# Performance work log

Measured on AMD Instinct MI355X. Metric: run time of the kernel, lower is better.

Reference implementation:

```python
import math
import jax, jax.numpy as jnp
from jax import lax

D_MODEL = 1024
BATCH = 8
SEQ = 8192
DEPTH = 2

GRID_W = 64
CTX_LEN = 256
MIX_WIDTH = D_MODEL
F_WIDTH = D_MODEL // 4
F_GROUPS = 4
F_GROUP_DIM = F_WIDTH // F_GROUPS
ATT_WIDTH = D_MODEL // 2
ATT_HEADS = 4
V_DIM = ATT_WIDTH // ATT_HEADS
QK_DIM = V_DIM // 2
ATT_SCALE = QK_DIM ** -0.5
Q_BLOCK = 128
ROPE_HALF = QK_DIM // 2
ROPE_FREQS = ROPE_HALF // 2
ROPE_BASE = 10000.0
LRU_WIDTH = D_MODEL // 4
LRU_BLOCKS = 4
LRU_BLOCK_DIM = LRU_WIDTH // LRU_BLOCKS
LRU_C = 8.0
CONV_W = 4
CONV_LEFT = (CONV_W - 1) // 2
Q_OFF = F_WIDTH
K_OFF = Q_OFF + ATT_HEADS * 2 * QK_DIM
V_OFF = K_OFF + ATT_HEADS * 2 * QK_DIM
Y_OFF = V_OFF + ATT_WIDTH
R_OFF = Y_OFF + LRU_WIDTH
IN_WIDTH = R_OFF + LRU_WIDTH
N_GROUPS = 4
EXPERTS_PER_GROUP = 8
N_EXPERTS = N_GROUPS * EXPERTS_PER_GROUP
TOP_K = 2
D_EXPERT = D_MODEL // 2
MOE_BLOCK = 256
N_MOD = 6
EPS = 1e-6


def _rms(x, g):
    xf = x.astype(jnp.float32)
    y = xf * lax.rsqrt(jnp.mean(xf * xf, axis=-1, keepdims=True) + EPS)
    return (y * g.astype(jnp.float32)).astype(x.dtype)


def _modulation(cond, w, b):
    m = jax.nn.silu(cond) @ w + b
    return [m[:, None, i * D_MODEL:(i + 1) * D_MODEL] for i in range(N_MOD)]


def _adaln(x, g, shift, scale):
    return _rms(x, g) * (1 + scale) + shift


def _fourier_mix(u):
    B, T, _ = u.shape
    z = u.astype(jnp.float32).reshape(B, T, F_GROUPS, F_GROUP_DIM)
    y = jnp.fft.fft2(z, axes=(1, 3), norm='ortho').real
    return y.reshape(B, T, F_WIDTH).astype(u.dtype)


def _rope_axis(x, ang):
    cos = jnp.cos(ang)[None, :, None, None, :]
    sin = jnp.sin(ang)[None, :, None, None, :]
    x1, x2 = x[..., :ROPE_FREQS], x[..., ROPE_FREQS:]
    return jnp.concatenate([x1 * cos - x2 * sin, x2 * cos + x1 * sin], axis=-1)


def _rope2d(x, ang_row, ang_col):
    y = jnp.concatenate([_rope_axis(x[..., :ROPE_HALF], ang_row),
                         _rope_axis(x[..., ROPE_HALF:], ang_col)], axis=-1)
    return y.astype(x.dtype)


def _diff_attend(q, k, v, lam):
    s = jnp.einsum('bqhmd,bkhmd->bhmqk', q, k).astype(jnp.float32) * ATT_SCALE
    p = jax.nn.softmax(s, axis=-1)
    a = p[:, :, 0] - lam * p[:, :, 1]
    return jnp.einsum('bhqk,bkhd->bqhd', a.astype(v.dtype), v)


def _diff_head_out(o, subln_g, lam_init):
    B, T = o.shape[0], o.shape[1]
    return (_rms(o, subln_g) * (1 - lam_init)).reshape(B, T, ATT_WIDTH)


def _dwconv_centred(x, w, b):
    T = x.shape[1]
    xp = jnp.pad(x, ((0, 0), (CONV_LEFT, CONV_W - 1 - CONV_LEFT), (0, 0)))
    out = b
    for k in range(CONV_W):
        out = out + xp[:, k:k + T] * w[k]
    return out


def _rglru_coeffs(xr, w_a, b_a, w_x, b_x, lam):
    B, T, _ = xr.shape
    xg = xr.reshape(B, T, LRU_BLOCKS, LRU_BLOCK_DIM)
    r = jax.nn.sigmoid(jnp.einsum('btgi,gio->btgo', xg, w_a).reshape(B, T, LRU_WIDTH) + b_a)
    i = jax.nn.sigmoid(jnp.einsum('btgi,gio->btgo', xg, w_x).reshape(B, T, LRU_WIDTH) + b_x)
    log_a = -LRU_C * r.astype(jnp.float32) * jax.nn.softplus(-lam.astype(jnp.float32))
    a = jnp.exp(log_a)
    bt = jnp.sqrt(-jnp.expm1(2.0 * log_a)) * (i * xr).astype(jnp.float32)
    return a, bt


def _scan_combine(left, right):
    a_l, b_l = left
    a_r, b_r = right
    return a_l * a_r, a_r * b_l + b_r


def _linear_scan(a, b, h0, reverse):
    if h0 is not None:
        idx = -1 if reverse else 0
        b = b.at[:, idx].add(a[:, idx] * h0)
    _, h = lax.associative_scan(_scan_combine, (a, b), reverse=reverse, axis=1)
    return h


def _mixer(hx, hc, p, lam_init, need_ctx):
    B, S, _ = hx.shape
    ux = hx @ p['w_in']
    uc = hc @ p['w_in']

    def split_qkv(u):
        T = u.shape[1]
        q = _rms(u[..., Q_OFF:K_OFF].reshape(B, T, ATT_HEADS, 2, QK_DIM), p['q_norm_g'])
        k = _rms(u[..., K_OFF:V_OFF].reshape(B, T, ATT_HEADS, 2, QK_DIM), p['k_norm_g'])
        v = u[..., V_OFF:Y_OFF].reshape(B, T, ATT_HEADS, V_DIM)
        return q, k, v

    qx, kx, vx = split_qkv(ux)
    qc, kc, vc = split_qkv(uc)
    rows_n = S // GRID_W
    row = jnp.repeat(jnp.arange(rows_n, dtype=jnp.float32), GRID_W)
    col = jnp.tile(jnp.arange(GRID_W, dtype=jnp.float32), rows_n)
    freqs = ROPE_BASE ** (-jnp.arange(ROPE_FREQS, dtype=jnp.float32) / ROPE_FREQS)
    ang_r = row[:, None] * freqs
    ang_c = col[:, None] * freqs
    qx = _rope2d(qx, ang_r, ang_c)
    kx = _rope2d(kx, ang_r, ang_c)
    lam = (jnp.exp(jnp.sum(p['lq1'] * p['lk1']).astype(jnp.float32))
           - jnp.exp(jnp.sum(p['lq2'] * p['lk2']).astype(jnp.float32)) + lam_init)
    k_all = jnp.concatenate([kc, kx], axis=1)
    v_all = jnp.concatenate([vc, vx], axis=1)
    nb = S // Q_BLOCK
    qb = qx.reshape(B, nb, Q_BLOCK, ATT_HEADS, 2, QK_DIM).transpose(1, 0, 2, 3, 4, 5)
    ob = lax.map(lambda qq: _diff_attend(qq, k_all, v_all, lam), qb)
    att_x = _diff_head_out(ob.transpose(1, 0, 2, 3, 4).reshape(B, S, ATT_HEADS, V_DIM),
                           p['subln_g'], lam_init)

    def coeffs(xr, d):
        return _rglru_coeffs(xr, p['gate_a_w'][d], p['gate_a_b'][d], p['gate_x_w'][d],
                             p['gate_x_b'][d], p['lru_lambda'][d])

    xr_c = _dwconv_centred(uc[..., R_OFF:], p['conv_w'], p['conv_b'])
    xr_x = _dwconv_centred(ux[..., R_OFF:], p['conv_w'], p['conv_b'])
    a, bt = coeffs(xr_c, 0)
    hc_f = _linear_scan(a, bt, None, False)
    a, bt = coeffs(xr_c, 1)
    hc_b = _linear_scan(a, bt, None, True)
    a, bt = coeffs(xr_x, 0)
    hx_f = _linear_scan(a, bt, hc_f[:, -1], False)
    a, bt = coeffs(xr_x, 1)
    hx_b = _linear_scan(a, bt, hc_b[:, 0], True)
    rec_x = (jax.nn.gelu(ux[..., Y_OFF:R_OFF]).astype(jnp.float32) * (hx_f + hx_b)).astype(hx.dtype)

    y_x = jnp.concatenate([_fourier_mix(ux[..., :F_WIDTH]), att_x, rec_x], axis=-1) @ p['w_out']
    if not need_ctx:
        return y_x, None
    att_c = _diff_head_out(_diff_attend(qc, kc, vc, lam), p['subln_g'], lam_init)
    rec_c = (jax.nn.gelu(uc[..., Y_OFF:R_OFF]).astype(jnp.float32) * (hc_f + hc_b)).astype(hc.dtype)
    y_c = jnp.concatenate([_fourier_mix(uc[..., :F_WIDTH]), att_c, rec_c], axis=-1) @ p['w_out']
    return y_x, y_c


def _hier_moe(xt, w_group, b_group, w_router, b_router, w1, w3, w2):
    N, D = xt.shape
    gp = jax.nn.softmax((xt @ w_group).astype(jnp.float32) + b_group, axis=-1)
    g_idx = jnp.argmax(gp, axis=-1).astype(jnp.int32)
    p_g = jnp.take_along_axis(gp, g_idx[:, None], axis=1)
    el = (xt @ w_router).astype(jnp.float32) + b_router
    cols = g_idx[:, None] * EXPERTS_PER_GROUP + jnp.arange(EXPERTS_PER_GROUP, dtype=jnp.int32)[None]
    el_g = jnp.take_along_axis(el, cols, axis=1)
    top_v, top_i = lax.top_k(el_g, TOP_K)
    wts = jax.nn.softmax(top_v, axis=-1) * p_g
    eid = g_idx[:, None] * EXPERTS_PER_GROUP + top_i.astype(jnp.int32)

    A = N * TOP_K
    eid_f = eid.reshape(A)
    tok_f = jnp.repeat(jnp.arange(N, dtype=jnp.int32), TOP_K)
    w_f = wts.reshape(A)
    order = jnp.argsort(eid_f)
    se, st, sw = eid_f[order], tok_f[order], w_f[order]
    counts = jnp.zeros((N_EXPERTS,), jnp.int32).at[eid_f].add(1)
    starts = jnp.cumsum(counts) - counts
    padded = (counts + MOE_BLOCK - 1) // MOE_BLOCK * MOE_BLOCK
    pends = jnp.cumsum(padded)
    pstarts = pends - padded
    dest = pstarts[se] + jnp.arange(A, dtype=jnp.int32) - starts[se]
    n_blocks = -(-A // MOE_BLOCK) + N_EXPERTS
    P = n_blocks * MOE_BLOCK
    slot_tok = jnp.full((P,), N, jnp.int32).at[dest].set(st)
    slot_w = jnp.zeros((P,), jnp.float32).at[dest].set(sw)
    block_exp = jnp.minimum(jnp.searchsorted(pends, jnp.arange(n_blocks, dtype=jnp.int32) * MOE_BLOCK,
                                             side='right'), N_EXPERTS - 1).astype(jnp.int32)
    xpad = jnp.concatenate([xt, jnp.zeros((1, D), xt.dtype)], axis=0)

    def body(acc, blk):
        e, toks, ws = blk
        xb = xpad[toks]
        hb = jax.nn.silu(xb @ w1[e]) * (xb @ w3[e])
        yb = (hb @ w2[e]) * ws[:, None].astype(xb.dtype)
        return acc.at[toks].add(yb), None

    acc, _ = lax.scan(body, jnp.zeros((N + 1, D), xt.dtype),
                      (block_exp, slot_tok.reshape(n_blocks, MOE_BLOCK), slot_w.reshape(n_blocks, MOE_BLOCK)))
    return acc[:N]


def setup_inputs(seed: int = 0) -> dict:
    key = jax.random.key(seed)
    ks = jax.random.split(key, 32)
    L, D = DEPTH, D_MODEL

    def nrm(k, shape, s):
        return jax.random.normal(k, shape, jnp.float32) * s

    u = jax.random.uniform(ks[22], (L, 2, LRU_WIDTH), jnp.float32, minval=0.9, maxval=0.999)
    s_lru = u ** (1.0 / LRU_C)
    return {
        'x': nrm(ks[0], (BATCH, SEQ, D), 1.0),
        'c': nrm(ks[1], (BATCH, D), 1.0),
        'ctx': nrm(ks[2], (BATCH, CTX_LEN, D), 1.0),
        'c_ctx': nrm(ks[3], (D,), 1.0),
        'w_mod': nrm(ks[4], (L, D, N_MOD * D), 0.5 * D ** -0.5),
        'b_mod': nrm(ks[5], (L, N_MOD * D), 0.01),
        'norm1_g': 1.0 + nrm(ks[6], (L, D), 0.02),
        'norm2_g': 1.0 + nrm(ks[7], (L, D), 0.02),
        'w_in': nrm(ks[8], (L, D, IN_WIDTH), D ** -0.5),
        'q_norm_g': 1.0 + nrm(ks[9], (L, QK_DIM), 0.02),
        'k_norm_g': 1.0 + nrm(ks[10], (L, QK_DIM), 0.02),
        'lambda_q1': nrm(ks[11], (L, QK_DIM), 0.1),
        'lambda_k1': nrm(ks[12], (L, QK_DIM), 0.1),
        'lambda_q2': nrm(ks[13], (L, QK_DIM), 0.1),
        'lambda_k2': nrm(ks[14], (L, QK_DIM), 0.1),
        'subln_g': 1.0 + nrm(ks[15], (L, V_DIM), 0.02),
        'conv_w': nrm(ks[16], (L, CONV_W, LRU_WIDTH), CONV_W ** -0.5),
        'conv_b': nrm(ks[17], (L, LRU_WIDTH), 0.01),
        'gate_a_w': nrm(ks[18], (L, 2, LRU_BLOCKS, LRU_BLOCK_DIM, LRU_BLOCK_DIM), LRU_BLOCK_DIM ** -0.5),
        'gate_a_b': nrm(ks[19], (L, 2, LRU_WIDTH), 0.01),
        'gate_x_w': nrm(ks[20], (L, 2, LRU_BLOCKS, LRU_BLOCK_DIM, LRU_BLOCK_DIM), LRU_BLOCK_DIM ** -0.5),
        'gate_x_b': nrm(ks[21], (L, 2, LRU_WIDTH), 0.01),
        'lru_lambda': jnp.log(s_lru) - jnp.log1p(-s_lru),
        'w_out': nrm(ks[23], (L, MIX_WIDTH, D), MIX_WIDTH ** -0.5),
        'w_group': nrm(ks[24], (L, D, N_GROUPS), D ** -0.5),
        'b_group': nrm(ks[25], (L, N_GROUPS), 0.01),
# ... rest of the reference not shown
```

## Files before the change

### kernel.hip

```cpp
#include <hip/hip_runtime.h>
#include <hip/hip_cooperative_groups.h>
#include <cstdio>
namespace cg = cooperative_groups;

typedef _Float16 half_t;
typedef _Float16 h8 __attribute__((ext_vector_type(8)));
typedef _Float16 h4 __attribute__((ext_vector_type(4)));
typedef __fp16 fp16x2 __attribute__((ext_vector_type(2)));
typedef unsigned u4 __attribute__((ext_vector_type(4)));
typedef float f4 __attribute__((ext_vector_type(4)));
typedef float f16v __attribute__((ext_vector_type(16)));
#define DI __device__ __forceinline__
__device__ __forceinline__ int tid_opaque() { int t = threadIdx.x; asm volatile("" : "+v"(t)); return t; }
#define TIDX tid_opaque()

constexpr int D = 1024, NB_ = 8, SEQ = 8192, CL = 256;
constexpr int TC = NB_ * CL;
constexpr int TX = NB_ * SEQ;
constexpr int TA = TC + TX;
constexpr int KV = CL + SEQ;
constexpr int NIN = 2560;
constexpr int LCAP = 2 * TA;
constexpr float EPS = 1e-6f;

struct Params {
  const float *x, *c, *ctx, *c_ctx, *w_mod, *b_mod, *norm1_g, *norm2_g, *w_in, *q_norm_g, *k_norm_g, *lq1, *lk1, *lq2, *lk2,
      *subln_g, *conv_w, *conv_b, *gate_a_w, *gate_a_b, *gate_x_w, *gate_x_b, *lru_lambda, *w_out, *w_group, *b_group,
      *w_router, *b_router, *w1, *w3, *w2;
  float* out; char* ws;
  half_t *WtIn, *WtOut, *Wt1, *Wt3, *Wt2;
  float* mod; float2* rope; float2* tw; half_t *DA, *DB, *DC; float* consts; int* cnt; int* qctr; float* tokW; int* list;
  float* xcbuf; half_t* WrH;
  half_t *hx, *mix, *q, *kall, *vT, *QF, *gy, *rr; float2* lsum; float* lcar; half_t* GA; half_t *H, *yA;
};


constexpr size_t al256(size_t x) { return (x + 255) & ~(size_t)255; }
constexpr size_t O_WtIn = 0;
constexpr size_t O_WtOut = O_WtIn + al256((size_t)2 * NIN * 1024 * 2);
constexpr size_t O_Wt1 = O_WtOut + al256((size_t)2 * 1024 * 1024 * 2);
constexpr size_t O_Wt3 = O_Wt1 + al256((size_t)64 * 524288 * 2);
constexpr size_t O_Wt2 = O_Wt3 + al256((size_t)64 * 524288 * 2);
constexpr size_t O_mod = O_Wt2 + al256((size_t)64 * 524288 * 2);
constexpr size_t O_rope = O_mod + al256((size_t)2 * 9 * 6144 * 4);
constexpr size_t O_tw = O_rope + al256(128 * 16 * 8);
constexpr size_t O_DA = O_tw + al256(8192 * 8);
constexpr size_t O_DB = O_DA + al256(16384 * 2);
constexpr size_t O_DC = O_DB + al256(32768 * 2);
constexpr size_t O_consts = O_DC + al256(131072 * 2);
constexpr size_t O_cnt = O_consts + 256;
constexpr size_t O_qctr = O_cnt + 256;
constexpr size_t O_tokW = O_qctr + 256;
constexpr size_t O_list = O_tokW + al256((size_t)2 * TA * 4);
constexpr size_t O_xcbuf = O_list + al256((size_t)32 * LCAP * 4);
constexpr size_t O_WrT = O_xcbuf + al256((size_t)TC * D * 4);
constexpr size_t O_hx = O_WrT + al256((size_t)2 * 2 * 48 * 1024 * 2);
constexpr size_t O_mix = O_hx + al256((size_t)TA * D * 2);
constexpr size_t O_regB = O_mix + al256((size_t)TA * D * 2);
constexpr size_t O_q = O_regB;
constexpr size_t O_kall = O_q + al256((size_t)TA * 512 * 2);
constexpr size_t O_vT = O_kall + al256((size_t)NB_ * KV * 512 * 2);
constexpr size_t O_QF = O_vT + al256((size_t)NB_ * 4 * 128 * KV * 2);
constexpr size_t O_gy = O_QF + al256((size_t)TA * 512 * 2);
constexpr size_t O_rr = O_gy + al256((size_t)TA * 256 * 2);
constexpr size_t O_lsum = O_rr + al256((size_t)TA * 256 * 2);
constexpr size_t O_lcar = O_lsum + al256((size_t)16 * 132 * 256 * 8);
constexpr size_t O_GA = O_lcar + al256((size_t)16 * 132 * 256 * 4);
constexpr size_t O_mixer_end = O_GA + al256((size_t)NB_ * 64 * 256 * 256 * 2);
constexpr size_t O_H = O_regB;
constexpr size_t O_yA = O_H + al256((size_t)(2 * TA + 32 * 256) * 512 * 2);
constexpr size_t O_moe_end = O_yA + al256((size_t)2 * TA * D * 2);
constexpr size_t WS_NEED = O_mixer_end > O_moe_end ? O_mixer_end : O_moe_end;
DI void bind_ws(Params& P) {
  char* w = P.ws;
  P.WtIn = (half_t*)(w + O_WtIn); P.WtOut = (half_t*)(w + O_WtOut); P.Wt1 = (half_t*)(w + O_Wt1); P.Wt3 = (half_t*)(w + O_Wt3); P.Wt2 = (half_t*)(w + O_Wt2);
  P.mod = (float*)(w + O_mod); P.rope = (float2*)(w + O_rope); P.tw = (float2*)(w + O_tw); P.DA = (half_t*)(w + O_DA); P.DB = (half_t*)(w + O_DB); P.DC = (half_t*)(w + O_DC);
  P.consts = (float*)(w + O_consts); P.cnt = (int*)(w + O_cnt); P.qctr = (int*)(w + O_qctr); P.tokW = (float*)(w + O_tokW); P.list = (int*)(w + O_list);
  P.xcbuf = (float*)(w + O_xcbuf); P.WrH = (half_t*)(w + O_WrT); P.hx = (half_t*)(w + O_hx); P.mix = (half_t*)(w + O_mix);
  P.q = (half_t*)(w + O_q); P.kall = (half_t*)(w + O_kall); P.vT = (half_t*)(w + O_vT); P.QF = (half_t*)(w + O_QF); P.gy = (half_t*)(w + O_gy); P.rr = (half_t*)(w + O_rr);
  P.lsum = (float2*)(w + O_lsum); P.lcar = (float*)(w + O_lcar); P.GA = (half_t*)(w + O_GA); P.H = (half_t*)(w + O_H); P.yA = (half_t*)(w + O_yA);
}
DI float shx(float v, int o) { int ln = TIDX & 63; return __builtin_bit_cast(float, __builtin_amdgcn_ds_bpermute((ln ^ o) << 2, __builtin_bit_cast(int, v))); }
DI float shi(float v, int idx) { return __builtin_bit_cast(float, __builtin_amdgcn_ds_bpermute(idx << 2, __builtin_bit_cast(int, v))); }
DI float wave_sum(float v) {
#pragma unroll
  for (int o = 32; o; o >>= 1) v += shx(v, o);
  return v;
}
DI void glds16(const void* g, void* l) {
  __builtin_amdgcn_global_load_lds((const unsigned*)g, (unsigned*)l, 16, 0, 0);
}
DI void wait_vm0() { asm volatile("s_waitcnt vmcnt(0)" ::: "memory"); }
DI f4 mfma16(h8 a, h8 b, f4 c) { return __builtin_amdgcn_mfma_f32_16x16x32_f16(a, b, c, 0, 0, 0); }
DI f16v mfma32(h8 a, h8 b, f16v c) { return __builtin_amdgcn_mfma_f32_32x32x16_f16(a, b, c, 0, 0, 0); }
DI unsigned pk2(float a, float b) { fp16x2 r = __builtin_amdgcn_cvt_pkrtz(a, b); return __builtin_bit_cast(unsigned, r); }
DI float sigmoidf_(float x) { return 1.f / (1.f + __expf(-x)); }
DI float gelu_tanh(float x) {
  float u = 0.7978845608028654f * (x + 0.044715f * x * x * x);
  float e = __expf(2.f * u);
  float t = 1.f - 2.f / (e + 1.f);
  return 0.5f * x * (1.f + t);
}
DI int row_mod(int r) { return r < TC ? 8 : ((r - TC) >> 13); }

DI void transpose_tile(const float* src, int lds_, half_t* dst, int ldd, float* tile) {
  const int tid = TIDX, n = tid & 63, kq = tid >> 6;
#pragma unroll 4
  for (int i = 0; i < 16; i++) { int k = i * 4 + kq; tile[k * 65 + n] = src[(size_t)k * lds_ + n]; }
  __syncthreads();
#pragma unroll 4
  for (int i = 0; i < 16; i++) { int nn = i * 4 + kq; dst[(size_t)nn * ldd + n] = (half_t)tile[n * 65 + nn]; }
  __syncthreads();
}

DI void phase0(const Params& P, char* smem) {
  float* tile = (float*)smem;
  const int tid = TIDX;
  constexpr int NT = 26112, NF = 128, NM = 192, NX = 6;
  for (int t = blockIdx.x; t < NT + NF + NM + NX; t += gridDim.x) {
    if (t < NT) {
      const float* src; half_t* dst; int lds_, ldd;
      if (t < 1024) {
        int l = t / 512, r = t % 512, kt = r / 32, nt = r % 32;
        src = P.w_in + (size_t)l * 1024 * 2304 + (size_t)kt * 64 * 2304 + 256 + nt * 64; lds_ = 2304;
        dst = P.WtIn + (size_t)l * NIN * 1024 + (size_t)(512 + nt * 64) * 1024 + kt * 64; ldd = 1024;
      } else if (t < 1536) {
        int u = t - 1024, l = u / 256, r = u % 256, kt = r / 16, nt = r % 16;
        src = P.w_out + (size_t)l * 1048576 + (size_t)kt * 64 * 1024 + nt * 64; lds_ = 1024;
        dst = P.WtOut + (size_t)l * 1048576 + (size_t)nt * 64 * 1024 + kt * 64; ldd = 1024;
      } else if (t < 1536 + 16384) {
        int u = t - 1536; const float* w = P.w1; half_t* o = P.Wt1;
        if (u >= 8192) { u -= 8192; w = P.w3; o = P.Wt3; }
        int le = u / 128, r = u % 128, kt = r / 8, nt = r % 8;
        src = w + (size_t)le * 524288 + (size_t)kt * 64 * 512 + nt * 64; lds_ = 512;
        dst = o + (size_t)le * 524288 + (size_t)nt * 64 * 1024 + kt * 64; ldd = 1024;
// ... 76 lines not shown
          P.DC[idx] = (half_t)((part == 0 ? c : s) * 0.0625f);
        }
      } else {
        for (int idx = tid; idx < 2 * 48 * 1024; idx += 256) {
          int l = idx / 49152, r = idx % 49152, col = r >> 10, k = r & 1023;
          float w = col < 4 ? P.w_group[((size_t)l * 1024 + k) * 4 + col] : (col < 36 ? P.w_router[((size_t)l * 1024 + k) * 32 + col - 4] : 0.f);
          half_t hi = (half_t)w, lo = (half_t)(w - (float)hi);
          P.WrH[(size_t)(l * 2) * 49152 + r] = hi; P.WrH[(size_t)(l * 2 + 1) * 49152 + r] = lo;
        }
        if (tid < 2) {
          int l = tid; float s1 = 0.f, s2 = 0.f, mq = 0.f, mk = 0.f;
          for (int i = 0; i < 64; i++) {
            s1 += P.lq1[l * 64 + i] * P.lk1[l * 64 + i]; s2 += P.lq2[l * 64 + i] * P.lk2[l * 64 + i];
            mq = fmaxf(mq, fabsf(P.q_norm_g[l * 64 + i])); mk = fmaxf(mk, fabsf(P.k_norm_g[l * 64 + i]));
          }
          float lam_init = 0.8f - 0.6f * expf(-0.3f * (float)l);
          P.consts[l * 4 + 0] = expf(s1) - expf(s2) + lam_init;
          P.consts[l * 4 + 1] = 8.f * mq * mk * 1.4426950408889634f * 1.002f - 15.f;
          P.consts[l * 4 + 2] = lam_init;
        }
        if (tid < 64) P.cnt[tid] = 0;
        if (tid < 64) P.qctr[tid] = 0;
      }
    }
  }
}

DI void row1_phase(const Params& P, int combine_l, int norm_l, int r_begin) {
  const int lane = TIDX & 63, gw = blockIdx.x * 4 + (TIDX >> 6), nw = gridDim.x * 4;
  for (int r = r_begin + gw; r < TA; r += nw) {
    const int n = row_mod(r);
    float v[16];
    if (combine_l < 0) {
      const float* src = r < TC ? P.ctx + (size_t)r * D : P.x + (size_t)(r - TC) * D;
#pragma unroll
      for (int i = 0; i < 4; i++) { float4 t = *(const float4*)(src + i * 256 + lane * 4); v[i*4] = t.x; v[i*4+1] = t.y; v[i*4+2] = t.z; v[i*4+3] = t.w; }
    } else {
      float* xm = r < TC ? P.xcbuf + (size_t)r * D : P.out + (size_t)(r - TC) * D;
      const float* g2 = P.mod + (size_t)(combine_l * 9 + n) * 6144 + 5 * 1024;
      const half_t* y0 = P.yA + (size_t)(2 * r) * D; const half_t* y1 = y0 + D;
#pragma unroll
      for (int i = 0; i < 4; i++) {
        int c = i * 256 + lane * 4;
        float4 t = *(const float4*)(xm + c); float4 g = *(const float4*)(g2 + c);
        h4 a = *(const h4*)(y0 + c); h4 b = *(const h4*)(y1 + c);
        t.x += g.x * ((float)a[0] + (float)b[0]); t.y += g.y * ((float)a[1] + (float)b[1]);
        t.z += g.z * ((float)a[2] + (float)b[2]); t.w += g.w * ((float)a[3] + (float)b[3]);
        *(float4*)(xm + c) = t;
        v[i*4] = t.x; v[i*4+1] = t.y; v[i*4+2] = t.z; v[i*4+3] = t.w;
      }
    }
    if (norm_l >= 0) {
      float ss = 0.f;
#pragma unroll
      for (int i = 0; i < 16; i++) ss += v[i] * v[i];
      ss = wave_sum(ss);
      const float rstd = rsqrtf(ss * (1.f / 1024.f) + EPS);
      const float* g = P.norm1_g + norm_l * 1024;
      const float* sh = P.mod + (size_t)(norm_l * 9 + n) * 6144; const float* sc = sh + 1024;
#pragma unroll
      for (int i = 0; i < 4; i++) {
        int c = i * 256 + lane * 4;
        float4 gg = *(const float4*)(g + c), s1 = *(const float4*)(sc + c), s0 = *(const float4*)(sh + c);
        h4 o;
        o[0] = (half_t)(v[i*4] * rstd * gg.x * (1.f + s1.x) + s0.x); o[1] = (half_t)(v[i*4+1] * rstd * gg.y * (1.f + s1.y) + s0.y);
        o[2] = (half_t)(v[i*4+2] * rstd * gg.z * (1.f + s1.z) + s0.z); o[3] = (half_t)(v[i*4+3] * rstd * gg.w * (1.f + s1.w) + s0.w);
        *(h4*)(P.hx + (size_t)r * D + c) = o;
      }
    }
  }
}

DI void row2_phase(const Params& P, int l, int r_begin, char* smem) {
  const int tid = TIDX, lane = tid & 63, wave = tid >> 6, fr = lane & 15, fq = lane >> 4;
  float* lg = (float*)smem + wave * 16 * 48;
  const half_t* Whi = P.WrH + (size_t)(l * 2) * 49152; const half_t* Wlo = Whi + 49152;
  const int ngroups = (TA - r_begin) >> 4, gw = blockIdx.x * 4 + wave, nw = gridDim.x * 4;
  const float* gam = P.norm2_g + l * 1024;
#pragma unroll 1
  for (int grp = gw; grp < ngroups; grp += nw) {
    const int r0 = r_begin + grp * 16, row = r0 + fr, n = row_mod(r0);
    const float* xm = (row < TC ? P.xcbuf + (size_t)row * D : P.out + (size_t)(row - TC) * D) + fq * 8;
    float ss = 0.f;
#pragma unroll 8
    for (int kk = 0; kk < 32; kk++) {
      float4 a = *(const float4*)(xm + kk * 32), b = *(const float4*)(xm + kk * 32 + 4);
      ss += a.x * a.x + a.y * a.y + a.z * a.z + a.w * a.w + b.x * b.x + b.y * b.y + b.z * b.z + b.w * b.w;
    }
    ss += shx(ss, 16); ss += shx(ss, 32);
    const float rstd = rsqrtf(ss * (1.f / 1024.f) + EPS);
    const float* sh = P.mod + (size_t)(l * 9 + n) * 6144 + 3 * 1024 + fq * 8; const float* sc = sh + 1024;
    f4 acc[3];
#pragma unroll
    for (int i = 0; i < 3; i++) acc[i] = (f4){0.f, 0.f, 0.f, 0.f};
    half_t* hxo = P.hx + (size_t)row * D + fq * 8;
#pragma unroll 2
    for (int kk = 0; kk < 32; kk++) {
      const int k0 = kk * 32;
      float x[8], g[8], s1[8], s0[8];
      *(float4*)&x[0] = *(const float4*)(xm + k0); *(float4*)&x[4] = *(const float4*)(xm + k0 + 4);
      *(float4*)&g[0] = *(const float4*)(gam + fq * 8 + k0); *(float4*)&g[4] = *(const float4*)(gam + fq * 8 + k0 + 4);
      *(float4*)&s1[0] = *(const float4*)(sc + k0); *(float4*)&s1[4] = *(const float4*)(sc + k0 + 4);
      *(float4*)&s0[0] = *(const float4*)(sh + k0); *(float4*)&s0[4] = *(const float4*)(sh + k0 + 4);
      h8 hi, lo;
#pragma unroll
      for (int i = 0; i < 8; i++) {
        float v = x[i] * rstd * g[i] * (1.f + s1[i]) + s0[i];
        hi[i] = (half_t)v; lo[i] = (half_t)(v - (float)hi[i]);
      }
      *(h8*)(hxo + k0) = hi;
#pragma unroll
      for (int n3 = 0; n3 < 3; n3++) {
        h8 bh = *(const h8*)(Whi + (size_t)(n3 * 16 + fr) * 1024 + k0 + fq * 8);
        h8 bl = *(const h8*)(Wlo + (size_t)(n3 * 16 + fr) * 1024 + k0 + fq * 8);
        acc[n3] = mfma16(hi, bh, acc[n3]); acc[n3] = mfma16(lo, bh, acc[n3]); acc[n3] = mfma16(hi, bl, acc[n3]);
      }
    }
    __builtin_amdgcn_wave_barrier();
#pragma unroll
    for (int n3 = 0; n3 < 3; n3++)
#pragma unroll
      for (int j = 0; j < 4; j++) lg[(fq * 4 + j) * 48 + n3 * 16 + fr] = acc[n3][j];
    __builtin_amdgcn_wave_barrier();
    if (lane < 16) {
      const int r = r0 + lane;
      const float* L = lg + lane * 48;
      float gl[4]; int gi = 0;
#pragma unroll
      for (int j = 0; j < 4; j++) gl[j] = L[j] + P.b_group[l * 4 + j];
      float gm = gl[0];
#pragma unroll
      for (int j = 1; j < 4; j++) if (gl[j] > gm) { gm = gl[j]; gi = j; }
      float gs = 0.f;
#pragma unroll
      for (int j = 0; j < 4; j++) gs += expf(gl[j] - gm);
      const float pg = 1.f / gs;
      float el[8];
#pragma unroll
      for (int j = 0; j < 8; j++) el[j] = L[4 + gi * 8 + j] + P.b_router[l * 32 + gi * 8 + j];
      int i0 = 0; float v0 = el[0];
#pragma unroll
      for (int j = 1; j < 8; j++) if (el[j] > v0) { v0 = el[j]; i0 = j; }
      int i1 = -1; float v1 = -3.0e38f;
#pragma unroll
      for (int j = 0; j < 8; j++) if (j != i0 && el[j] > v1) { v1 = el[j]; i1 = j; }
      const float ex = expf(v1 - v0);
      const float w0 = pg / (1.f + ex), w1 = pg * ex / (1.f + ex);
      const int e0 = gi * 8 + i0, e1 = gi * 8 + i1;
      int p0 = atomicAdd(&P.cnt[l * 32 + e0], 1); P.list[(size_t)e0 * LCAP + p0] = 2 * r;
      int p1 = atomicAdd(&P.cnt[l * 32 + e1], 1); P.list[(size_t)e1 * LCAP + p1] = 2 * r + 1;
      P.tokW[2 * r] = w0; P.tokW[2 * r + 1] = w1;
    }
    __builtin_amdgcn_wave_barrier();
  }
}

DI h8 lds128(unsigned a) { h8 r; asm volatile("ds_read_b128 %0, %1" : "=v"(r) : "v"(a)); return r; }
DI void tie(h8& x) { asm volatile("" : "+v"(x)); }
DI unsigned lds_addr(const void* p) { return (unsigned)(size_t)p; }
#define WAIT_LGKM(n) asm volatile("s_waitcnt lgkmcnt(" #n ")" ::: "memory")
DI void raw_barrier() { asm volatile("" ::: "memory"); __builtin_amdgcn_s_barrier(); asm volatile("" ::: "memory"); }
DI void slot_rc(int i, int& row, int& coff) { int s = i * 256 + TIDX; row = s >> 3; coff = ((s & 7) ^ ((row >> 1) & 7)) * 8; }

template <class AF, class BF>
DI void gemm256(AF aptr, BF bptr, int nk, char* smem, f4 (&acc)[8][4]) {
  const int tid = TIDX, lane = tid & 63, wave = tid >> 6, fr = lane & 15, fq = lane >> 4, wr = wave >> 1, wc = wave & 1;
#pragma unroll
  for (int m = 0; m < 8; m++)
#pragma unroll
    for (int n = 0; n < 4; n++) acc[m][n] = (f4){0.f, 0.f, 0.f, 0.f};
  auto issue = [&](int kt, int st) {
    char* d = smem + st * 49152 + tid * 16;
#pragma unroll
    for (int i = 0; i < 8; i++) glds16(aptr(i) + kt * 64, d + i * 4096);
#pragma unroll
    for (int i = 0; i < 4; i++) glds16(bptr(i) + kt * 64, d + 32768 + i * 4096);
  };
  const unsigned sw = (unsigned)((fq ^ (fr >> 1)) << 4);
  const unsigned offA = (wr * 128 + fr) * 128 + sw, offB = 32768 + (wc * 64 + fr) * 128 + sw;
// ... 266 lines not shown
#pragma unroll 1
  for (int it = 0;; it++) {
    int rt, nt;
    if (!xcd_tile(it, tb[32], 8, rt, nt)) break;
    if (rt >= tb[32]) continue;
    asm volatile("" : "+s"(rt), "+s"(nt));
    int e = 0;
    while (tb[e + 1] <= rt) e++;
    const int rl = rt - tb[e], cnt = P.cnt[l * 32 + e];
    const int* lst = P.list + (size_t)e * LCAP;
    f4 acc[8][4];
    {
      const half_t* a0 = P.H + ((size_t)rt * 256 + srow) * 512 + sc;
      const half_t* b0 = P.Wt2 + ((size_t)(l * 32 + e) * 1024 + nt * 128 + srow) * 512 + sc;
      gemm256([&](int i) { return a0 + (size_t)i * 32 * 512; }, [&](int i) { return b0 + (size_t)i * 32 * 512; }, 8, smem, acc);
    }
    {
      const int tid2 = TIDX, wave2 = tid2 >> 6, wr2 = wave2 >> 1, wc2 = wave2 & 1;
      char* stg = smem + 98304 + wave2 * 12288;
      float wrow = 0.f;
      wave_store_tile([&](int m, int n, int j) { return acc[m][n][j]; }, stg,
        [&](int r) -> half_t* {
          const int idx = rl * 256 + wr2 * 128 + r;
          if (idx >= cnt) return nullptr;
          const int a = lst[idx]; wrow = P.tokW[a];
          return P.yA + (size_t)a * D + nt * 128 + wc2 * 64;
        },
        [&](int, h8& v) {
#pragma unroll
          for (int u = 0; u < 8; u++) v[u] = (half_t)(wrow * (float)v[u]);
        });
    }
  }
}

DI int swap23(int x) { return (x & ~12) | ((x & 4) << 1) | ((x & 8) >> 1); }
DI void attn_item(const Params& P, int l, int b, int head, int row0, int nkeys, char* smem) {
  const int tid = TIDX, lane = tid & 63, wave = tid >> 6, ql = lane & 31, hh = lane >> 5;
  const float lam = P.consts[l * 4 + 0], negc = -P.consts[l * 4 + 1], lam_init = P.consts[l * 4 + 2];
  const int myrow = row0 + wave * 32 + ql;
  h8 qf[2][4];
  {
    const half_t* qp = P.q + (size_t)myrow * 512 + head * 128 + hh * 8;
#pragma unroll
    for (int m = 0; m < 2; m++)
#pragma unroll
      for (int s = 0; s < 4; s++) { qf[m][s] = *(const h8*)(qp + m * 64 + s * 16); }
#pragma unroll
    for (int m = 0; m < 2; m++)
#pragma unroll
      for (int s = 0; s < 4; s++) tie(qf[m][s]);
  }
  f16v o0[4], o1[4];
#pragma unroll
  for (int dt = 0; dt < 4; dt++)
#pragma unroll
    for (int i = 0; i < 16; i++) { o0[dt][i] = 0.f; o1[dt][i] = 0.f; }
  float ls0 = 0.f, ls1 = 0.f;
  const half_t* kp[4]; const half_t* vp[4];
  {
    const half_t* kbase = P.kall + (size_t)b * KV * 512 + head * 128;
    const half_t* vbase = P.vT + (size_t)(b * 4 + head) * 128 * KV;
#pragma unroll
    for (int i = 0; i < 4; i++) {
      int s = i * 256 + tid;
      int row = s >> 4, c = (s & 15) ^ (row & 15); kp[i] = kbase + (size_t)row * 512 + c * 8;
      int vr = s >> 3, vc = (s & 7) ^ ((vr >> 1) & 7); vp[i] = vbase + (size_t)vr * KV + vc * 8;
    }
  }
  const int ntile = nkeys >> 6;
  const unsigned sbase = lds_addr(smem);
  auto issue = [&](int t) {
    char* d = smem + (t % 3) * 32768 + tid * 16;
#pragma unroll
    for (int i = 0; i < 4; i++) { glds16(kp[i] + (size_t)t * 64 * 512, d + i * 4096); glds16(vp[i] + t * 64, d + 16384 + i * 4096); }
  };
  unsigned koff[2];
  const int kr_lo = swap23(ql), ksw = kr_lo & 15;
  koff[0] = kr_lo * 256; koff[1] = (32 + kr_lo) * 256;
  unsigned voff[4];
#pragma unroll
  for (int dt = 0; dt < 4; dt++) { int vrow = dt * 32 + ql; voff[dt] = 16384 + vrow * 128; }
  const int vsw = (ql >> 1) & 7;
  h8 pp0[2], pp1[2];
  unsigned pendV = 0; int pendkt = 0; bool pend = false;
  issue(0);
#pragma unroll 1
  for (int t = 0; t < ntile; t++) {
    wait_vm0();
    raw_barrier();
    if (t + 1 < ntile) issue(t + 1);
    const unsigned cur = sbase + (t % 3) * 32768;
#pragma unroll 1
    for (int kt = 0; kt < 2; kt++) {
      h8 kf[8];
#pragma unroll
      for (int st = 0; st < 4; st++) {
        kf[st] = lds128(cur + koff[kt] + (((st * 2 + hh) ^ ksw) << 4));
        kf[4 + st] = lds128(cur + koff[kt] + (((8 + st * 2 + hh) ^ ksw) << 4));
      }
      h8 vf[8];
      if (pend) {
#pragma unroll
        for (int sp = 0; sp < 2; sp++)
#pragma unroll
          for (int dt = 0; dt < 4; dt++) vf[sp * 4 + dt] = lds128(pendV + voff[dt] + (((pendkt * 4 + sp * 2 + hh) ^ vsw) << 4));
      }
      if (pend) WAIT_LGKM(8); else WAIT_LGKM(0);
#pragma unroll
      for (int i = 0; i < 8; i++) tie(kf[i]);
      f16v s0, s1;
#pragma unroll
      for (int i = 0; i < 16; i++) { s0[i] = negc; s1[i] = negc; }
#pragma unroll
      for (int st = 0; st < 4; st++) { s0 = mfma32(kf[st], qf[0][st], s0); s1 = mfma32(kf[4 + st], qf[1][st], s1); }
      if (pend) {
        WAIT_LGKM(0);
#pragma unroll
        for (int i = 0; i < 8; i++) tie(vf[i]);
#pragma unroll
        for (int sp = 0; sp < 2; sp++)
#pragma unroll
          for (int dt = 0; dt < 4; dt++) { o0[dt] = mfma32(vf[sp * 4 + dt], pp0[sp], o0[dt]); o1[dt] = mfma32(vf[sp * 4 + dt], pp1[sp], o1[dt]); }
      }
#pragma unroll
      for (int i = 0; i < 16; i++) { s0[i] = __builtin_amdgcn_exp2f(s0[i]); ls0 += s0[i]; s1[i] = __builtin_amdgcn_exp2f(s1[i]); ls1 += s1[i]; }
#pragma unroll
      for (int sp = 0; sp < 2; sp++) {
        u4 a, c;
        a[0] = pk2(s0[8*sp+0], s0[8*sp+1]); a[1] = pk2(s0[8*sp+2], s0[8*sp+3]); a[2] = pk2(s0[8*sp+4], s0[8*sp+5]); a[3] = pk2(s0[8*sp+6], s0[8*sp+7]);
        c[0] = pk2(s1[8*sp+0], s1[8*sp+1]); c[1] = pk2(s1[8*sp+2], s1[8*sp+3]); c[2] = pk2(s1[8*sp+4], s1[8*sp+5]); c[3] = pk2(s1[8*sp+6], s1[8*sp+7]);
        pp0[sp] = __builtin_bit_cast(h8, a); pp1[sp] = __builtin_bit_cast(h8, c);
      }
      pend = true; pendV = cur; pendkt = kt;
    }
  }
  {
    h8 vf[8];
#pragma unroll
    for (int sp = 0; sp < 2; sp++)
#pragma unroll
      for (int dt = 0; dt < 4; dt++) vf[sp * 4 + dt] = lds128(pendV + voff[dt] + (((pendkt * 4 + sp * 2 + hh) ^ vsw) << 4));
    WAIT_LGKM(0);
#pragma unroll
    for (int i = 0; i < 8; i++) tie(vf[i]);
#pragma unroll
    for (int sp = 0; sp < 2; sp++)
#pragma unroll
      for (int dt = 0; dt < 4; dt++) { o0[dt] = mfma32(vf[sp * 4 + dt], pp0[sp], o0[dt]); o1[dt] = mfma32(vf[sp * 4 + dt], pp1[sp], o1[dt]); }
  }
  raw_barrier();
  ls0 += shx(ls0, 32); ls1 += shx(ls1, 32);
  const float i0 = 1.f / ls0, i1 = lam / ls1;
  float ss = 0.f;
#pragma unroll
  for (int dt = 0; dt < 4; dt++)
#pragma unroll
    for (int i = 0; i < 16; i++) { float v = o0[dt][i] * i0 - o1[dt][i] * i1; o0[dt][i] = v; ss += v * v; }
  ss += shx(ss, 32);
  const float mult = rsqrtf(ss * (1.f / 128.f) + EPS) * (1.f - lam_init);
  const float* sg = P.subln_g + l * 128;
  half_t* dst = P.mix + (size_t)myrow * D + 256 + head * 128;
#pragma unroll
  for (int dt = 0; dt < 4; dt++)
#pragma unroll
    for (int g = 0; g < 4; g++) {
      const int d0 = dt * 32 + 8 * g + 4 * hh;
      float4 gv = *(const float4*)(sg + d0);
      h4 o; o[0] = (half_t)(o0[dt][4*g] * mult * gv.x); o[1] = (half_t)(o0[dt][4*g+1] * mult * gv.y);
      o[2] = (half_t)(o0[dt][4*g+2] * mult * gv.z); o[3] = (half_t)(o0[dt][4*g+3] * mult * gv.w);
      *(h4*)(dst + d0) = o;
    }
}

DI int swz128(int row, int colh) { return row * 128 + ((((colh >> 3)) ^ ((row >> 1) & 7)) << 4) + (colh & 7) * 2; }
DI void lru_load_w(const Params& P, int l, int g, char* Wt) {
  const int tid = TIDX;
  for (int dg = 0; dg < 4; dg++) {
    const int dir = dg >> 1;
    const float* w = ((dg & 1) ? P.gate_x_w : P.gate_a_w) + ((size_t)((l * 2 + dir) * 4 + g)) * 4096;
    for (int idx = tid; idx < 4096; idx += 256) { int i = idx >> 6, o = idx & 63; *(half_t*)(Wt + dg * 8192 + swz128(o, i)) = (half_t)w[idx]; }
  }
}
DI void lru_tile(const Params& P, int l, int b, int tile, int g, char* smem, bool final) {
  const int tid = TIDX, lane = tid & 63, wave = tid >> 6, fr = lane & 15, fq = lane >> 4;
  char* Wt = smem;
  char* xr16 = smem + 32768;
  float2* ab = (float2*)(smem + 40960);
  half_t* raw = (half_t*)(smem + 40960);
  float2* subst = (float2*)(smem + 73728);
  const int ch = tid & 63, tq = tid >> 6, gc = g * 64 + ch;
  const int T = tile < 4 ? CL : SEQ;
  const int t0 = tile < 4 ? tile * 64 : (tile - 4) * 64;
  const int rowbase = tile < 4 ? b * CL : TC + b * SEQ;
  __syncthreads();
  for (int idx = tid; idx < 67 * 8; idx += 256) {
    int row = idx >> 3, c = idx & 7, tt = t0 - 1 + row;
    h8 v = {0, 0, 0, 0, 0, 0, 0, 0};
    if (tt >= 0 && tt < T) v = *(const h8*)(P.rr + (size_t)(rowbase + tt) * 256 + g * 64 + c * 8);
    *(h8*)(raw + row * 64 + c * 8) = v;
  }
  float gyv[16];
  if (final) {
#pragma unroll
    for (int e = 0; e < 16; e++) gyv[e] = (float)P.gy[(size_t)(rowbase + t0 + tq * 16 + e) * 256 + gc];
  }
  const float cw0 = P.conv_w[(l * 4 + 0) * 256 + gc], cw1 = P.conv_w[(l * 4 + 1) * 256 + gc], cw2 = P.conv_w[(l * 4 + 2) * 256 + gc],
              cw3 = P.conv_w[(l * 4 + 3) * 256 + gc], cb = P.conv_b[l * 256 + gc];
  __syncthreads();
  {
    float v[19];
#pragma unroll
    for (int e = 0; e < 19; e++) v[e] = (float)raw[(tq * 16 + e) * 64 + ch];
    __syncthreads();
#pragma unroll
    for (int e = 0; e < 16; e++) {
      float xv = cb + cw0 * v[e] + cw1 * v[e + 1] + cw2 * v[e + 2] + cw3 * v[e + 3];
      *(half_t*)(xr16 + swz128(tq * 16 + e, ch)) = (half_t)xv;
// ... 148 lines not shown
        float gr = acc[ms][ns][j], gi = acc[ms + 2][ns][j];
        d0[ns * 16] = (half_t)(gr * w.x + gi * w.y);
        d0[(size_t)128 * 256 + ns * 16] = (half_t)(gi * w.x - gr * w.y);
      }
    }
}
DI void fftB_item(const Params& P, int it, char* smem) {
  const int b = it >> 7, f1 = (it >> 1) & 63, chh = it & 1;
  const int lane = TIDX & 63, wave = TIDX >> 6, fr = lane & 15, fq = lane >> 4, wr = wave >> 1, wc = wave & 1;
  __syncthreads();
  fft_load(P.GA + (size_t)(b * 64 + f1) * 256 * 256 + chh * 128, 256, 256, smem, 512, 0);
  __syncthreads();
  f4 acc[4][4]; zero44(acc);
  fft_mma(P.DB, 256, 8, smem, 512, acc, [&](int ms) { return wr * 64 + ms * 16 + fr; });
#pragma unroll
  for (int ms = 0; ms < 4; ms++)
#pragma unroll
    for (int j = 0; j < 4; j++) {
      const int f2 = wr * 64 + ms * 16 + fq * 4 + j;
      half_t* d0 = P.mix + (size_t)(TC + b * SEQ + f1 + 64 * f2) * D + chh * 128 + wc * 64 + fr;
#pragma unroll
      for (int ns = 0; ns < 4; ns++) d0[ns * 16] = (half_t)acc[ms][ns][j];
    }
}
DI void fftC_item(const Params& P, int it, char* smem) {
  const int b = it >> 1, chh = it & 1;
  const int lane = TIDX & 63, wave = TIDX >> 6, fr = lane & 15, fq = lane >> 4, wr = wave >> 1, wc = wave & 1;
#pragma unroll 1
  for (int mh = 0; mh < 2; mh++) {
    f4 acc[4][4]; zero44(acc);
#pragma unroll 1
    for (int part = 0; part < 2; part++) {
      __syncthreads();
      fft_load(P.QF + (size_t)(b * CL) * 512 + part * 256 + chh * 128, 512, 256, smem, 512, 0);
      __syncthreads();
      fft_mma(P.DC + part * 256, 512, 8, smem, 512, acc, [&](int ms) { return mh * 128 + wr * 64 + ms * 16 + fr; });
    }
#pragma unroll
    for (int ms = 0; ms < 4; ms++)
#pragma unroll
      for (int j = 0; j < 4; j++) {
        const int f = mh * 128 + wr * 64 + ms * 16 + fq * 4 + j;
        half_t* d0 = P.mix + (size_t)(b * CL + f) * D + chh * 128 + wc * 64 + fr;
#pragma unroll
        for (int ns = 0; ns < 4; ns++) d0[ns * 16] = (half_t)acc[ms][ns][j];
      }
  }
}

#ifndef MX
#define MX 15
#endif
DI void mix_phase(const Params& P, int l, char* smem, int* s_item, int qi) {
  const int nL = 0, nA = 0, nC = l == 0 ? 64 : 0, nFA = 2048, nFC = l == 0 ? 16 : 0;
  const int total = nL + nA + nC + nFA + nFC;
  {
    const int g = blockIdx.x & 3;
    lru_load_w(P, l, g, smem);
    for (int u = blockIdx.x >> 2; u < NB_ * 132; u += gridDim.x >> 2) lru_tile(P, l, u / 132, u % 132, g, smem, false);
  }
  int stage = 0;
  for (;;) {
    __syncthreads();
    if (TIDX == 0) *s_item = stage == 0 ? atomicAdd(&P.qctr[8 + qi * 8 + (blockIdx.x & 7)], 1) : atomicAdd(&P.qctr[qi], 1);
    __syncthreads();
    int it = *s_item;
    int kind = -1, b = 0, head = 0, row0 = 0, nk = 0;
    if (stage == 0) {
      if (it >= 256) { stage = 1; continue; }
      const int pair = (blockIdx.x & 7) + 8 * (it >> 6);
      b = pair >> 2; head = pair & 3; row0 = TC + b * SEQ + (it & 63) * 128; nk = KV; kind = 0;
    } else {
      if (it >= total) break;
      if (it < nC) { b = it >> 3; head = (it >> 1) & 3; row0 = b * CL + (it & 1) * 128; nk = CL; kind = 0; }
      else if (it < nC + nFA) { kind = 1; it -= nC; }
      else { kind = 2; it -= nC + nFA; }
    }
    if (kind == 0) attn_item(P, l, b, head, row0, nk, smem);
    else if (kind == 1) fftA_item(P, it, smem);
    else fftC_item(P, it, smem);
  }
}

__global__ void __launch_bounds__(256, 1) fwd_megakernel(Params Pin) {
  Params P = Pin; bind_ws(P);
  __shared__ __attribute__((aligned(16))) char smem[147456];
  __shared__ int tb[33];
  __shared__ int s_item;
  cg::grid_group grid = cg::this_grid();
#ifndef PH
#define PH 0xFFFF
#endif
#if PH & 1
  phase0(P, smem);
#endif
  grid.sync();
  for (int l = 0; l < 2; l++) {
#if PH & 2
    row1_phase(P, l == 0 ? -1 : 0, l, 0);
#endif
    grid.sync();
#if PH & 4
    gemm_in_phase(P, l, smem);
#ifdef DUP_GEMM
    grid.sync();
    gemm_in_phase(P, l, smem);
#endif
#endif
    grid.sync();
#if PH & 8
    mix_phase(P, l, smem, &s_item, l);
#ifdef DUP_MIX
    grid.sync();
    mix_phase(P, l, smem, &s_item, 2 + l);
#endif
#endif
    grid.sync();
#if PH & 16
    if (blockIdx.x >= gridDim.x - 16) lru_carry_item(P, gridDim.x - 1 - blockIdx.x);
    for (int it = blockIdx.x; it < 1024; it += gridDim.x) fftB_item(P, it, smem);
#endif
    grid.sync();
#if PH & 512
    {
      const int g = blockIdx.x & 3;
      __syncthreads();
      lru_load_w(P, l, g, smem);
      for (int u = blockIdx.x >> 2; u < NB_ * 132; u += gridDim.x >> 2) lru_tile(P, l, u / 132, u % 132, g, smem, true);
    }
#endif
    grid.sync();
#if PH & 32
    gemm_out_phase(P, l, smem);
#endif
    grid.sync();
#if PH & 64
    row2_phase(P, l, l == 0 ? 0 : TC, smem);
#endif
    grid.sync();
#if PH & 128
    moe_e1_phase(P, l, smem, tb);
#ifdef DUP_GEMM
    grid.sync();
    moe_e1_phase(P, l, smem, tb);
#endif
#endif
    grid.sync();
#if PH & 256
    moe_e2_phase(P, l, smem, tb);
#ifdef DUP_GEMM
    grid.sync();
    moe_e2_phase(P, l, smem, tb);
#endif
#endif
    grid.sync();
  }
#if PH & 2
  row1_phase(P, 1, -1, TC);
#endif
}

extern "C" void kernel_launch(void* const* d_in, const int* in_sizes, int n_in, void* d_out, int out_size, void* d_ws, size_t ws_size,
                              hipStream_t stream) {
  static int grid_blocks = 0;
  if (!grid_blocks) {
    int dev = 0, cus = 0, per_cu = 0;
    hipGetDevice(&dev);
    hipDeviceGetAttribute(&cus, hipDeviceAttributeMultiprocessorCount, dev);
    hipOccupancyMaxActiveBlocksPerMultiprocessor(&per_cu, fwd_megakernel, 256, 0);
    if (per_cu > 2) per_cu = 2;
    grid_blocks = cus * per_cu;
  }
  Params p{};
  const float** pin = (const float**)&p;
  for (int i = 0; i < 31; i++) pin[i] = (const float*)d_in[i];
  p.out = (float*)d_out;
  p.ws = (char*)d_ws;
  if (WS_NEED > ws_size) { fprintf(stderr, "workspace too small: need %zu have %zu\n", (size_t)WS_NEED, ws_size); return; }
  void* args[] = {&p};
  hipError_t e = hipLaunchCooperativeKernel((void*)fwd_megakernel, dim3(grid_blocks), dim3(256), args, 0, stream);
  if (e != hipSuccess) fprintf(stderr, "cooperative launch failed: %s (grid %d)\n", hipGetErrorString(e), grid_blocks);
}
```

Baseline: 12.36 ms.

## Replace grid.sync with counter barrier, restructure attention K loads, unroll row2

Replaces cooperative-groups grid.sync calls inside the layer loop with a hand-written monotonically increasing atomic counter barrier (reset by a memset before launch), aiming to cut barrier latency. The attention inner loop now loads K fragments for both key halves of a tile up front and runs a shared half-step lambda, starting the QK MFMA chain from a precomputed constant vector. It also raises unroll factors in the row2 RMS-norm loops. The custom barrier relies on correct fences and an extra memset launch, and the larger unrolls and hoisted loads increase register pressure.

```diff
diff --git a/kernel.hip b/kernel.hip
--- a/kernel.hip
+++ b/kernel.hip
@@ -50,7 +50,8 @@
 constexpr size_t O_consts = O_DC + al256(131072 * 2);
 constexpr size_t O_cnt = O_consts + 256;
 constexpr size_t O_qctr = O_cnt + 256;
-constexpr size_t O_tokW = O_qctr + 256;
+constexpr size_t O_bar = O_qctr + 256;
+constexpr size_t O_tokW = O_bar + 256;
 constexpr size_t O_list = O_tokW + al256((size_t)2 * TA * 4);
 constexpr size_t O_xcbuf = O_list + al256((size_t)32 * LCAP * 4);
 constexpr size_t O_WrT = O_xcbuf + al256((size_t)TC * D * 4);
@@ -293,9 +294,9 @@
     const int r0 = r_begin + grp * 16, row = r0 + fr, n = row_mod(r0);
     const float* xm = (row < TC ? P.xcbuf + (size_t)row * D : P.out + (size_t)(row - TC) * D) + fq * 8;
     float ss = 0.f;
-#pragma unroll 8
+#pragma unroll 16
     for (int kk = 0; kk < 32; kk++) {
-      float4 a = *(const float4*)(xm + kk * 32), b = *(const float4*)(xm + kk * 32 + 4);
+      const float4 a = *(const float4*)(xm + kk * 32), b = *(const float4*)(xm + kk * 32 + 4);
       ss += a.x * a.x + a.y * a.y + a.z * a.z + a.w * a.w + b.x * b.x + b.y * b.y + b.z * b.z + b.w * b.w;
     }
     ss += shx(ss, 16); ss += shx(ss, 32);
@@ -305,7 +306,7 @@
 #pragma unroll
     for (int i = 0; i < 3; i++) acc[i] = (f4){0.f, 0.f, 0.f, 0.f};
     half_t* hxo = P.hx + (size_t)row * D + fq * 8;
-#pragma unroll 2
+#pragma unroll 4
     for (int kk = 0; kk < 32; kk++) {
       const int k0 = kk * 32;
       float x[8], g[8], s1[8], s0[8];
@@ -738,8 +739,42 @@
 #pragma unroll
   for (int dt = 0; dt < 4; dt++) { int vrow = dt * 32 + ql; voff[dt] = 16384 + vrow * 128; }
   const int vsw = (ql >> 1) & 7;
+  f16v negcv;
+#pragma unroll
+  for (int i = 0; i < 16; i++) negcv[i] = negc;
   h8 pp0[2], pp1[2];
   unsigned pendV = 0; int pendkt = 0; bool pend = false;
+  auto half_step = [&](h8 (&kf)[8], unsigned cur, int kt) {
+    h8 vf[8];
+    if (pend) {
+#pragma unroll
+      for (int sp = 0; sp < 2; sp++)
+#pragma unroll
+        for (int dt = 0; dt < 4; dt++) vf[sp * 4 + dt] = lds128(pendV + voff[dt] + (((pendkt * 4 + sp * 2 + hh) ^ vsw) << 4));
+    }
+    f16v s0 = mfma32(kf[0], qf[0][0], negcv), s1 = mfma32(kf[4], qf[1][0], negcv);
+#pragma unroll
+    for (int st = 1; st < 4; st++) { s0 = mfma32(kf[st], qf[0][st], s0); s1 = mfma32(kf[4 + st], qf[1][st], s1); }
+    if (pend) {
+      WAIT_LGKM(0);
+#pragma unroll
+      for (int i = 0; i < 8; i++) tie(vf[i]);
+#pragma unroll
+      for (int sp = 0; sp < 2; sp++)
+#pragma unroll
+        for (int dt = 0; dt < 4; dt++) { o0[dt] = mfma32(vf[sp * 4 + dt], pp0[sp], o0[dt]); o1[dt] = mfma32(vf[sp * 4 + dt], pp1[sp], o1[dt]); }
+    }
+#pragma unroll
+    for (int i = 0; i < 16; i++) { s0[i] = __builtin_amdgcn_exp2f(s0[i]); ls0 += s0[i]; s1[i] = __builtin_amdgcn_exp2f(s1[i]); ls1 += s1[i]; }
+#pragma unroll
+    for (int sp = 0; sp < 2; sp++) {
+      u4 a, c;
+      a[0] = pk2(s0[8*sp+0], s0[8*sp+1]); a[1] = pk2(s0[8*sp+2], s0[8*sp+3]); a[2] = pk2(s0[8*sp+4], s0[8*sp+5]); a[3] = pk2(s0[8*sp+6], s0[8*sp+7]);
+      c[0] = pk2(s1[8*sp+0], s1[8*sp+1]); c[1] = pk2(s1[8*sp+2], s1[8*sp+3]); c[2] = pk2(s1[8*sp+4], s1[8*sp+5]); c[3] = pk2(s1[8*sp+6], s1[8*sp+7]);
+      pp0[sp] = __builtin_bit_cast(h8, a); pp1[sp] = __builtin_bit_cast(h8, c);
+    }
+    pend = true; pendV = cur; pendkt = kt;
+  };
   issue(0);
 #pragma unroll 1
   for (int t = 0; t < ntile; t++) {
@@ -747,49 +782,25 @@
     raw_barrier();
     if (t + 1 < ntile) issue(t + 1);
     const unsigned cur = sbase + (t % 3) * 32768;
-#pragma unroll 1
-    for (int kt = 0; kt < 2; kt++) {
-      h8 kf[8];
-#pragma unroll
-      for (int st = 0; st < 4; st++) {
-        kf[st] = lds128(cur + koff[kt] + (((st * 2 + hh) ^ ksw) << 4));
-        kf[4 + st] = lds128(cur + koff[kt] + (((8 + st * 2 + hh) ^ ksw) << 4));
-      }
-      h8 vf[8];
-      if (pend) {
-#pragma unroll
-        for (int sp = 0; sp < 2; sp++)
-#pragma unroll
-          for (int dt = 0; dt < 4; dt++) vf[sp * 4 + dt] = lds128(pendV + voff[dt] + (((pendkt * 4 + sp * 2 + hh) ^ vsw) << 4));
-      }
-      if (pend) WAIT_LGKM(8); else WAIT_LGKM(0);
-#pragma unroll
-      for (int i = 0; i < 8; i++) tie(kf[i]);
-      f16v s0, s1;
-#pragma unroll
-      for (int i = 0; i < 16; i++) { s0[i] = negc; s1[i] = negc; }
-#pragma unroll
-      for (int st = 0; st < 4; st++) { s0 = mfma32(kf[st], qf[0][st], s0); s1 = mfma32(kf[4 + st], qf[1][st], s1); }
-      if (pend) {
-        WAIT_LGKM(0);
-#pragma unroll
-        for (int i = 0; i < 8; i++) tie(vf[i]);
-#pragma unroll
-        for (int sp = 0; sp < 2; sp++)
-#pragma unroll
-          for (int dt = 0; dt < 4; dt++) { o0[dt] = mfma32(vf[sp * 4 + dt], pp0[sp], o0[dt]); o1[dt] = mfma32(vf[sp * 4 + dt], pp1[sp], o1[dt]); }
-      }
-#pragma unroll
-      for (int i = 0; i < 16; i++) { s0[i] = __builtin_amdgcn_exp2f(s0[i]); ls0 += s0[i]; s1[i] = __builtin_amdgcn_exp2f(s1[i]); ls1 += s1[i]; }
-#pragma unroll
-      for (int sp = 0; sp < 2; sp++) {
-        u4 a, c;
-        a[0] = pk2(s0[8*sp+0], s0[8*sp+1]); a[1] = pk2(s0[8*sp+2], s0[8*sp+3]); a[2] = pk2(s0[8*sp+4], s0[8*sp+5]); a[3] = pk2(s0[8*sp+6], s0[8*sp+7]);
-        c[0] = pk2(s1[8*sp+0], s1[8*sp+1]); c[1] = pk2(s1[8*sp+2], s1[8*sp+3]); c[2] = pk2(s1[8*sp+4], s1[8*sp+5]); c[3] = pk2(s1[8*sp+6], s1[8*sp+7]);
-        pp0[sp] = __builtin_bit_cast(h8, a); pp1[sp] = __builtin_bit_cast(h8, c);
-      }
-      pend = true; pendV = cur; pendkt = kt;
-    }
+    h8 kfa[8], kfb[8];
+#pragma unroll
+    for (int st = 0; st < 4; st++) {
+      kfa[st] = lds128(cur + koff[0] + (((st * 2 + hh) ^ ksw) << 4));
+      kfa[4 + st] = lds128(cur + koff[0] + (((8 + st * 2 + hh) ^ ksw) << 4));
+    }
+#pragma unroll
+    for (int st = 0; st < 4; st++) {
+      kfb[st] = lds128(cur + koff[1] + (((st * 2 + hh) ^ ksw) << 4));
+      kfb[4 + st] = lds128(cur + koff[1] + (((8 + st * 2 + hh) ^ ksw) << 4));
+    }
+    WAIT_LGKM(8);
+#pragma unroll
+    for (int i = 0; i < 8; i++) tie(kfa[i]);
+    half_step(kfa, cur, 0);
+    WAIT_LGKM(0);
+#pragma unroll
+    for (int i = 0; i < 8; i++) tie(kfb[i]);
+    half_step(kfb, cur, 1);
   }
   {
     h8 vf[8];
@@ -1104,12 +1115,26 @@
   }
 }
 
+DI void grid_barrier(unsigned* ctr, unsigned target) {
+  asm volatile("s_waitcnt vmcnt(0)" ::: "memory");
+  __syncthreads();
+  if (threadIdx.x == 0) {
+    __builtin_amdgcn_fence(__ATOMIC_RELEASE, "agent");
+    asm volatile("s_waitcnt vmcnt(0)" ::: "memory");
+    __hip_atomic_fetch_add(ctr, 1u, __ATOMIC_RELAXED, __HIP_MEMORY_SCOPE_AGENT);
+    while (__hip_atomic_load(ctr, __ATOMIC_RELAXED, __HIP_MEMORY_SCOPE_AGENT) < target) __builtin_amdgcn_s_sleep(1);
+    __builtin_amdgcn_fence(__ATOMIC_ACQUIRE, "agent");
+    asm volatile("s_waitcnt vmcnt(0)" ::: "memory");
+  }
+  __syncthreads();
+}
 __global__ void __launch_bounds__(256, 1) fwd_megakernel(Params Pin) {
   Params P = Pin; bind_ws(P);
   __shared__ __attribute__((aligned(16))) char smem[147456];
   __shared__ int tb[33];
   __shared__ int s_item;
   cg::grid_group grid = cg::this_grid();
+  unsigned* bar = (unsigned*)(P.ws + O_bar); unsigned bk = 0;
 #ifndef PH
 #define PH 0xFFFF
 #endif
@@ -1121,28 +1146,28 @@
 #if PH & 2
     row1_phase(P, l == 0 ? -1 : 0, l, 0);
 #endif
-    grid.sync();
+    grid_barrier(bar, (++bk) * gridDim.x);
 #if PH & 4
     gemm_in_phase(P, l, smem);
 #ifdef DUP_GEMM
-    grid.sync();
+    grid_barrier(bar, (++bk) * gridDim.x);
     gemm_in_phase(P, l, smem);
 #endif
 #endif
-    grid.sync();
+    grid_barrier(bar, (++bk) * gridDim.x);
 #if PH & 8
     mix_phase(P, l, smem, &s_item, l);
 #ifdef DUP_MIX
-    grid.sync();
+    grid_barrier(bar, (++bk) * gridDim.x);
     mix_phase(P, l, smem, &s_item, 2 + l);
 #endif
 #endif
-    grid.sync();
+    grid_barrier(bar, (++bk) * gridDim.x);
 #if PH & 16
     if (blockIdx.x >= gridDim.x - 16) lru_carry_item(P, gridDim.x - 1 - blockIdx.x);
     for (int it = blockIdx.x; it < 1024; it += gridDim.x) fftB_item(P, it, smem);
 #endif
-    grid.sync();
+    grid_barrier(bar, (++bk) * gridDim.x);
 #if PH & 512
     {
       const int g = blockIdx.x & 3;
@@ -1151,31 +1176,31 @@
       for (int u = blockIdx.x >> 2; u < NB_ * 132; u += gridDim.x >> 2) lru_tile(P, l, u / 132, u % 132, g, smem, true);
     }
 #endif
-    grid.sync();
+    grid_barrier(bar, (++bk) * gridDim.x);
 #if PH & 32
     gemm_out_phase(P, l, smem);
 #endif
-    grid.sync();
+    grid_barrier(bar, (++bk) * gridDim.x);
 #if PH & 64
     row2_phase(P, l, l == 0 ? 0 : TC, smem);
 #endif
-    grid.sync();
+    grid_barrier(bar, (++bk) * gridDim.x);
 #if PH & 128
     moe_e1_phase(P, l, smem, tb);
 #ifdef DUP_GEMM
-    grid.sync();
+    grid_barrier(bar, (++bk) * gridDim.x);
     moe_e1_phase(P, l, smem, tb);
 #endif
 #endif
-    grid.sync();
+    grid_barrier(bar, (++bk) * gridDim.x);
 #if PH & 256
     moe_e2_phase(P, l, smem, tb);
 #ifdef DUP_GEMM
-    grid.sync();
+    grid_barrier(bar, (++bk) * gridDim.x);
     moe_e2_phase(P, l, smem, tb);
 #endif
 #endif
-    grid.sync();
+    grid_barrier(bar, (++bk) * gridDim.x);
   }
 #if PH & 2
   row1_phase(P, 1, -1, TC);
@@ -1199,6 +1224,7 @@
   p.out = (float*)d_out;
   p.ws = (char*)d_ws;
   if (WS_NEED > ws_size) { fprintf(stderr, "workspace too small: need %zu have %zu\n", (size_t)WS_NEED, ws_size); return; }
+  hipMemsetAsync((char*)d_ws + O_bar, 0, 256, stream);
   void* args[] = {&p};
   hipError_t e = hipLaunchCooperativeKernel((void*)fwd_megakernel, dim3(grid_blocks), dim3(256), args, 0, stream);
   if (e != hipSuccess) fprintf(stderr, "cooperative launch failed: %s (grid %d)\n", hipGetErrorString(e), grid_blocks);
```

New measurement: 11.97 ms. 3.2% less time.
